# Performance work log

Hardware: AMD Instinct MI355X
Metric: run time of the kernel (lower is better)

## Reference

```python
import math
import jax, jax.numpy as jnp
from jax import lax

D_MODEL = 2048
BATCH = 16
SEQ = 2048
DEPTH = 2

CHUNK = 64
Q_BLOCK = 128
NORM_EPS = 1e-6
D_FF = ((8 * D_MODEL // 3 + 127) // 128) * 128

RET_WIDTH = D_MODEL // 2
RET_HEADS = 4
RET_HEAD_DIM = RET_WIDTH // RET_HEADS
RET_THETA = 10000.0

SSM_WIDTH = D_MODEL - RET_WIDTH
SSM_GROUP = 16
SSM_GROUPS = SSM_WIDTH // SSM_GROUP
SSM_STATE = 64
DT_MIN = 1e-3
DT_MAX = 1e-1

DIFF_HEAD_DIM = 128
DIFF_HEADS = D_MODEL // (2 * DIFF_HEAD_DIM)
ROPE_THETA = 500000.0
ROPE_FRAC = 4

N_EVEN = (DEPTH + 1) // 2
N_ODD = DEPTH // 2


def rms_norm(x, g):
    xf = x.astype(jnp.float32)
    y = xf * lax.rsqrt(jnp.mean(xf * xf, axis=-1, keepdims=True) + NORM_EPS)
    return (y * g.astype(jnp.float32)).astype(x.dtype)


def head_rms(x):
    xf = x.astype(jnp.float32)
    return (xf * lax.rsqrt(jnp.mean(xf * xf, axis=-1, keepdims=True) + NORM_EPS)).astype(x.dtype)


def swiglu(x, w_gate, w_up, w_down):
    return (jax.nn.silu(x @ w_gate) * (x @ w_up)) @ w_down


def rope_tables(seq, rot_dim, theta):
    inv = 1.0 / (theta ** (jnp.arange(0, rot_dim, 2, dtype=jnp.float32) / rot_dim))
    ang = jnp.arange(seq, dtype=jnp.float32)[:, None] * inv[None, :]
    return jnp.cos(ang), jnp.sin(ang)


def apply_rotary(x, cos, sin):
    half = cos.shape[-1]
    c = cos[:, None, :].astype(x.dtype)
    s = sin[:, None, :].astype(x.dtype)
    x1 = x[..., :half]
    x2 = x[..., half:2 * half]
    return jnp.concatenate([x1 * c - x2 * s, x2 * c + x1 * s, x[..., 2 * half:]], axis=-1)


def retention(q, k, v):
    b, s, h, d = q.shape
    nc = s // CHUNK
    dt = q.dtype
    log_g = jnp.log(1.0 - 2.0 ** (-5.0 - jnp.arange(h, dtype=jnp.float32)))
    idx = jnp.arange(CHUNK, dtype=jnp.float32)
    intra_decay = jnp.exp(log_g[:, None, None] * jnp.abs(idx[:, None] - idx[None, :])).astype(dt)
    q_decay = jnp.exp(log_g[None, :] * (idx[:, None] + 1.0)).astype(dt)[None, :, :, None]
    k_decay = jnp.exp(log_g[None, :] * (CHUNK - 1.0 - idx[:, None])).astype(dt)[None, :, :, None]
    chunk_decay = jnp.exp(log_g * CHUNK).astype(dt)[None, :, None, None]
    k = k * (d ** -0.5)
    qc = q.reshape(b, nc, CHUNK, h, d)
    kc = k.reshape(b, nc, CHUNK, h, d)
    vc = v.reshape(b, nc, CHUNK, h, d)
    scores = jnp.einsum('bnihd,bnjhd->bnhij', qc, kc) * intra_decay
    intra = jnp.einsum('bnhij,bnjhd->bnihd', scores, vc)

    def step(state, xs):
        q_i, k_i, v_i = xs
        inter = jnp.einsum('bihd,bhde->bihe', q_i * q_decay, state)
        state = state * chunk_decay + jnp.einsum('bjhd,bjhe->bhde', k_i * k_decay, v_i)
        return state, inter

    xs = (jnp.moveaxis(qc, 1, 0), jnp.moveaxis(kc, 1, 0), jnp.moveaxis(vc, 1, 0))
    _, inter = lax.scan(step, jnp.zeros((b, h, d, d), dt), xs)
    out = intra + jnp.moveaxis(inter, 0, 1)
    return out.reshape(b, s, h, d)


def s5_block(u, lam_re, lam_im, log_step, b_re, b_im, c_re, c_im, d_skip, w_glu, b_glu):
    bsz, s, _ = u.shape
    dt = u.dtype
    ug = u.reshape(bsz, s, SSM_GROUPS, SSM_GROUP)
    f32 = jnp.float32
    step = jnp.exp(log_step.astype(f32))[:, None]
    lr = lam_re.astype(f32)
    li = lam_im.astype(f32)
    mag = jnp.exp(lr * step)
    a_re = mag * jnp.cos(li * step)
    a_im = mag * jnp.sin(li * step)
    den = lr * lr + li * li
    nr = a_re - 1.0
    f_re = (nr * lr + a_im * li) / den
    f_im = (a_im * lr - nr * li) / den
    br = b_re.astype(f32)
    bi = b_im.astype(f32)
    bb_re = (f_re[..., None] * br - f_im[..., None] * bi).astype(dt)
    bb_im = (f_re[..., None] * bi + f_im[..., None] * br).astype(dt)
    x_re = jnp.einsum('bsgp,gnp->bsgn', ug, bb_re)
    x_im = jnp.einsum('bsgp,gnp->bsgn', ug, bb_im)
    shape = (1, s, SSM_GROUPS, SSM_STATE)
    a_re_s = jnp.broadcast_to(a_re.astype(dt)[None, None], shape)
    a_im_s = jnp.broadcast_to(a_im.astype(dt)[None, None], shape)

    def combine(left, right):
        ar1, ai1, br1, bi1 = left
        ar2, ai2, br2, bi2 = right
        return (ar1 * ar2 - ai1 * ai2,
                ar1 * ai2 + ai1 * ar2,
                ar2 * br1 - ai2 * bi1 + br2,
                ar2 * bi1 + ai2 * br1 + bi2)

    _, _, h_re, h_im = lax.associative_scan(combine, (a_re_s, a_im_s, x_re, x_im), axis=1)
    y = (jnp.einsum('bsgn,gpn->bsgp', h_re, c_re) - jnp.einsum('bsgn,gpn->bsgp', h_im, c_im))
    y = y.reshape(bsz, s, SSM_WIDTH) + d_skip * u
    z = jax.nn.gelu(y)
    return z * jax.nn.sigmoid(z @ w_glu + b_glu)


def retention_s5_mixer(h, w_in, w_out, lam_re, lam_im, log_step, b_re, b_im, c_re, c_im,
                       d_skip, w_glu, b_glu, ret_cos, ret_sin):
    b, s, _ = h.shape
    proj = h @ w_in
    q, k, v, g, u = jnp.split(proj, [RET_WIDTH, 2 * RET_WIDTH, 3 * RET_WIDTH, 4 * RET_WIDTH], axis=-1)
    q = apply_rotary(q.reshape(b, s, RET_HEADS, RET_HEAD_DIM), ret_cos, ret_sin)
    k = apply_rotary(k.reshape(b, s, RET_HEADS, RET_HEAD_DIM), ret_cos, ret_sin)
    v = v.reshape(b, s, RET_HEADS, RET_HEAD_DIM)
    y_a = head_rms(retention(q, k, v)).reshape(b, s, RET_WIDTH) * jax.nn.silu(g)
    y_b = s5_block(u, lam_re, lam_im, log_step, b_re, b_im, c_re, c_im, d_skip, w_glu, b_glu)
    return jnp.concatenate([y_a, y_b], axis=-1) @ w_out


def diff_attention(h, w_qkv, w_out, lq1, lk1, lq2, lk2, subln, cos, sin, lambda_init):
    b, s, _ = h.shape
    q, k, v = jnp.split(h @ w_qkv, 3, axis=-1)
    q = apply_rotary(q.reshape(b, s, 2 * DIFF_HEADS, DIFF_HEAD_DIM), cos, sin)
    k = apply_rotary(k.reshape(b, s, 2 * DIFF_HEADS, DIFF_HEAD_DIM), cos, sin)
    q = q.reshape(b, s, DIFF_HEADS, 2, DIFF_HEAD_DIM)
    k = k.reshape(b, s, DIFF_HEADS, 2, DIFF_HEAD_DIM)
    v = v.reshape(b, s, DIFF_HEADS, 2 * DIFF_HEAD_DIM)
    f32 = jnp.float32
    lam = (jnp.exp(jnp.sum(lq1.astype(f32) * lk1.astype(f32)))
           - jnp.exp(jnp.sum(lq2.astype(f32) * lk2.astype(f32))) + lambda_init)
    scale = DIFF_HEAD_DIM ** -0.5
    neg = jnp.finfo(f32).min
    outs = []
    for blk in range(s // Q_BLOCK):
        q0 = blk * Q_BLOCK
        kv_end = q0 + Q_BLOCK
        qb = q[:, q0:kv_end]
        kb = k[:, :kv_end]
        vb = v[:, :kv_end]
        sc = jnp.einsum('bqhcd,bkhcd->bhcqk', qb, kb).astype(f32) * scale
        q_chunk = jnp.arange(q0, kv_end) // CHUNK
        k_chunk = jnp.arange(kv_end) // CHUNK
        sc = jnp.where(q_chunk[:, None] >= k_chunk[None, :], sc, neg)
        p = jax.nn.softmax(sc, axis=-1)
        attn = p[:, :, 0] - lam * p[:, :, 1]
        outs.append(jnp.einsum('bhqk,bkhe->bqhe', attn.astype(v.dtype), vb))
    o = jnp.concatenate(outs, axis=1)
    o = rms_norm(o, subln) * (1.0 - lambda_init)
    return o.reshape(b, s, D_MODEL) @ w_out


def setup_inputs(seed: int = 0) -> dict:
    key = jax.random.key(seed)
    ks = jax.random.split(key, 32)
    f32 = jnp.float32
    D = D_MODEL

    def nrm(k, shape, scale):
        return jax.random.normal(k, shape, f32) * scale

    n_idx = jnp.arange(SSM_STATE, dtype=f32)
    return {
        "x": jax.random.normal(ks[0], (BATCH, SEQ, D), f32),
        "ffn_norm": 1.0 + nrm(ks[1], (DEPTH, 2, D), 0.01),
        "ffn_w_gate": nrm(ks[2], (DEPTH, 2, D, D_FF), D ** -0.5),
        "ffn_w_up": nrm(ks[3], (DEPTH, 2, D, D_FF), D ** -0.5),
        "ffn_w_down": nrm(ks[4], (DEPTH, 2, D_FF, D), D_FF ** -0.5),
        "mix_norm": 1.0 + nrm(ks[5], (DEPTH, D), 0.01),
        "ab_w_in": nrm(ks[6], (N_EVEN, D, 4 * RET_WIDTH + SSM_WIDTH), D ** -0.5),
        "ab_w_out": nrm(ks[7], (N_EVEN, RET_WIDTH + SSM_WIDTH, D), (RET_WIDTH + SSM_WIDTH) ** -0.5),
        "ssm_lambda_re": -0.5 + nrm(ks[8], (N_EVEN, SSM_GROUPS, SSM_STATE), 0.01),
        "ssm_lambda_im": math.pi * n_idx + nrm(ks[9], (N_EVEN, SSM_GROUPS, SSM_STATE), 0.01),
        "ssm_log_step": jax.random.uniform(ks[10], (N_EVEN, SSM_GROUPS), f32,
                                           math.log(DT_MIN), math.log(DT_MAX)),
        "ssm_b_re": nrm(ks[11], (N_EVEN, SSM_GROUPS, SSM_STATE, SSM_GROUP), (2 * SSM_GROUP) ** -0.5),
        "ssm_b_im": nrm(ks[12], (N_EVEN, SSM_GROUPS, SSM_STATE, SSM_GROUP), (2 * SSM_GROUP) ** -0.5),
        "ssm_c_re": nrm(ks[13], (N_EVEN, SSM_GROUPS, SSM_GROUP, SSM_STATE), SSM_STATE ** -0.5),
        "ssm_c_im": nrm(ks[14], (N_EVEN, SSM_GROUPS, SSM_GROUP, SSM_STATE), SSM_STATE ** -0.5),
        "ssm_d": nrm(ks[15], (N_EVEN, SSM_WIDTH), 1.0),
        "ssm_w_glu": nrm(ks[16], (N_EVEN, SSM_WIDTH, SSM_WIDTH), SSM_WIDTH ** -0.5),
        "ssm_b_glu": nrm(ks[17], (N_EVEN, SSM_WIDTH), 0.01),
        "c_w_qkv": nrm(ks[18], (N_ODD, D, 3 * D), D ** -0.5),
        "c_w_out": nrm(ks[19], (N_ODD, D, D), D ** -0.5),
        "c_lambda_q1": nrm(ks[20], (N_ODD, DIFF_HEAD_DIM), 0.1),
        "c_lambda_k1": nrm(ks[21], (N_ODD, DIFF_HEAD_DIM), 0.1),
        "c_lambda_q2": nrm(ks[22], (N_ODD, DIFF_HEAD_DIM), 0.1),
        "c_lambda_k2": nrm(ks[23], (N_ODD, DIFF_HEAD_DIM), 0.1),
        "c_subln": 1.0 + nrm(ks[24], (N_ODD, 2 * DIFF_HEAD_DIM), 0.01),
        "final_norm": 1.0 + nrm(ks[25], (D,), 0.01),
    }


def reference(x, ffn_norm, ffn_w_gate, ffn_w_up, ffn_w_down, mix_norm, ab_w_in, ab_w_out,
              ssm_lambda_re, ssm_lambda_im, ssm_log_step, ssm_b_re, ssm_b_im, ssm_c_re, ssm_c_im,
# ... rest of the reference not shown
```

## Files before the change

kernel.hip:

```cpp
#include <hip/hip_runtime.h>
#include <hip/hip_cooperative_groups.h>
#include <cstdio>
#include <cstdint>
namespace cg = cooperative_groups;

#define LAS __attribute__((address_space(3)))
typedef unsigned short bf16_t;
typedef unsigned long long u64_t;
constexpr float SSQ_FIX = 16777216.0f, SSQ_INV = 1.0f / 16777216.0f;
typedef short bf16x8 __attribute__((ext_vector_type(8)));
typedef short s16x4 __attribute__((ext_vector_type(4)));
typedef float f32x4 __attribute__((ext_vector_type(4)));
typedef float f32x16 __attribute__((ext_vector_type(16)));
typedef unsigned u32x4 __attribute__((ext_vector_type(4)));
typedef unsigned u32x2 __attribute__((ext_vector_type(2)));

#ifndef MK_PER_PHASE
#define MK_PER_PHASE 0
#endif

constexpr int TT = 32768, SEQ = 2048, DM = 2048, DFF = 5504, NGU = 2 * DFF;
constexpr int PW = 5120, QW = 6144;
constexpr float EPS = 1e-6f;
constexpr float LAMBDA_INIT = 0.35550906759f;
constexpr float QSCALE = 0.08838834764831845f * 1.4426950408889634f;

constexpr size_t MiB = 1u << 20;
constexpr size_t WS_CTL = 0;
constexpr size_t WS_RCOS = 1 * MiB, WS_RSIN = 2 * MiB, WS_ACOS = 3 * MiB, WS_ASIN = 3 * MiB + 128 * 1024, WS_S5A = 3 * MiB + 512 * 1024, WS_S5BB = 4 * MiB;
constexpr size_t WS_W = 8 * MiB;
constexpr size_t SZ_WGU = (size_t)NGU * DM * 2, SZ_WD = (size_t)DM * DFF * 2;
constexpr size_t WS_WGU = WS_W, WS_WD = WS_WGU + 4 * SZ_WGU, WS_WIN = WS_WD + 4 * SZ_WD, WS_WOUT = WS_WIN + (size_t)PW * DM * 2,
                 WS_WGLU = WS_WOUT + (size_t)DM * DM * 2, WS_WQKV = WS_WGLU + (size_t)1024 * 1024 * 2, WS_WCO = WS_WQKV + (size_t)QW * DM * 2,
                 WS_WEND = WS_WCO + (size_t)DM * DM * 2;
constexpr size_t WS_XN = 328 * MiB;
constexpr size_t WS_BIG = 456 * MiB;
constexpr size_t WS_Z = WS_BIG + (size_t)TT * PW * 2;
constexpr size_t WS_YC = WS_BIG + (size_t)TT * QW * 2;
constexpr size_t WS_END = WS_YC + (size_t)TT * DM * 2;
constexpr size_t WS_SSQ = 5 * MiB;
static_assert(WS_WEND <= WS_XN && WS_XN + (size_t)TT * DM * 2 <= WS_BIG && WS_Z + (size_t)TT * 1024 * 2 <= WS_END, "ws map");

constexpr int LDS_BYTES = 147456;

namespace pg8 {
constexpr int BM = 256, BK = 64, HALF = 128, HTB = HALF * BK * 2, STAGE_BYTES = 8 * HTB, NXCD = 8, WGM = 8;
__host__ __device__ __forceinline__ int lds_byte(int r, int c) { const int st = (r >> 4) * 2 + (c >> 5), rr = r & 15, cc = c & 31, ob = rr * 64 + cc * 2; return st * 1024 + (ob ^ (((ob >> 9) & 1) << 5)); }
__host__ __device__ __forceinline__ void stage_rc(int b, int& R, int& C) { const int st = b / 1024, sb = b % 1024, swz = sb ^ (((sb >> 9) & 1) << 5); R = (st >> 1) * 16 + swz / 64; C = (st & 1) * 32 + (swz % 64) / 2; }
__host__ __device__ __forceinline__ int perm32(int rho) { const int n = rho >> 4, i = rho & 15; return 8 * (i >> 2) + 4 * n + (i & 3); }
struct Unit { int pm, pn; };
struct Gemm { const bf16_t* A; const bf16_t* Bt; int M, N, K; };
struct StaticOrder {
    int nM, nN, nwg, G, c;
    __host__ __device__ void init(int M, int N, int G_, int c_) { nM = M / BM; nN = N / BM; nwg = nM * nN; G = G_; c = c_; }
    __host__ __device__ bool next(int i, Unit& u) const {
        const long L = (long)i * G + c; if (L >= nwg) return false;
        int wgid = (int)L; { const int q = nwg / NXCD, r = nwg % NXCD, xcd = wgid % NXCD, off = wgid / NXCD; wgid = (xcd < r ? xcd * (q + 1) : r * (q + 1) + (xcd - r) * q) + off; }
        const int nig = WGM * nN, gid = wgid / nig, fm = gid * WGM, gsz = (nM - fm) < WGM ? (nM - fm) : WGM;
        u.pm = fm + ((wgid % nig) % gsz); u.pn = (wgid % nig) / gsz; return true;
    }
    __device__ __forceinline__ void a_ready(const Unit&) const {}
    __device__ __forceinline__ void done(const Unit&) const {}
};
__device__ __forceinline__ unsigned cvt_pk_bf16(float lo, float hi) { unsigned r; asm volatile("v_cvt_pk_bf16_f32 %0, %1, %2" : "=v"(r) : "v"(lo), "v"(hi)); return r; }

template <class Epi, class Sched, bool ALIGN_EPI = false, bool SP2 = false>
__device__ __forceinline__ void gemm_phase(LAS unsigned char* lds, const Gemm g, const Sched S, const Epi E) {
    const int tid = threadIdx.x, wid = __builtin_amdgcn_readfirstlane(tid >> 6), lane = tid & 63, wr = wid >> 2, wc = wid & 3, fr = lane & 15, fq = lane >> 4;
    const int K = g.K, nt = K / BK;
    unsigned voffA[2], voffB[2];
#pragma unroll
    for (int i = 0; i < 2; ++i) { int R, C; stage_rc(tid * 16 + i * 8192, R, C); const int Rb = Epi::PERM ? ((R & ~31) + perm32(R & 31)) : R;
        voffA[i] = (unsigned)(R * K + C) * 2u; voffB[i] = (unsigned)(Rb * K + C) * 2u; }
    const size_t kstep = (size_t)(BK * 2);
    const size_t hstep = (size_t)HALF * K * 2;
    const size_t tstep = 2 * hstep;
    const unsigned ldsw = (unsigned)wid * 1024u;
    const int aoff = lds_byte(wr * 64 + fr, fq * 8), boff = lds_byte(wc * 32 + fr, fq * 8);
#define PG8_SA(b, h) (((b) * 2 + (h)) * HTB)
#define PG8_SB(b, h) ((4 + (b) * 2 + (h)) * HTB)
#define PG8_STAGE(bufoff, gbase, voff) do { _Pragma("unroll") for (int _i = 0; _i < 2; ++_i) \
// ... 236 lines not shown
            for (int m = 0; m < 4; ++m) {
                const int row = u.pm * 256 + ai * 128 + wr * 64 + m * 16 + fr;
                const float sc = sc0 * __builtin_amdgcn_rsqf(rsv[ai][m] * (1.0f / DM) + EPS);
                const f32x4 c = cv[ai][m], s = sv[ai][m];
#pragma unroll
                for (int bj = 0; bj < 2; ++bj) {
                    const f32x4 x0 = acc[ai][bj][m][0], x1 = acc[ai][bj][m][1];
                    const f32x4 n0 = (x0 * c - x1 * s) * sc, n1 = (x1 * c + x0 * s) * sc;
                    bf16_t* p = O + (size_t)row * QW + col0 + bj * 128;
                    u32x2 w0; w0.x = cvt_pk_bf16(n0[0], n0[1]); w0.y = cvt_pk_bf16(n0[2], n0[3]); *(u32x2*)p = w0;
                    u32x2 w1; w1.x = cvt_pk_bf16(n1[0], n1[1]); w1.y = cvt_pk_bf16(n1[2], n1[3]); *(u32x2*)(p + 16) = w1;
                }
            }
    }
};
struct EpiGlu {
    static constexpr bool PERM = true, AFTER_DRAIN = false;
    const bf16_t* Z; const float* bias; bf16_t* Y;
    __device__ __forceinline__ void operator()(const f32x4 (&acc)[2][2][4][2], const Unit& u, int wr, int wc, int fr, int fq) const {
        const int row0 = u.pm * 256 + wr * 64 + fr, col0 = u.pn * 256 + wc * 32 + 8 * fq;
#pragma unroll
        for (int bj = 0; bj < 2; ++bj) {
            const f32x4 bv0 = *(const f32x4*)(bias + col0 + bj * 128), bv1 = *(const f32x4*)(bias + col0 + bj * 128 + 4);
            u32x4 zz[2][4];
#pragma unroll
            for (int ai = 0; ai < 2; ++ai)
#pragma unroll
                for (int m = 0; m < 4; ++m) zz[ai][m] = *(const u32x4*)(Z + (size_t)(row0 + ai * 128 + m * 16) * 1024 + col0 + bj * 128);
#pragma unroll
            for (int ai = 0; ai < 2; ++ai)
#pragma unroll
                for (int m = 0; m < 4; ++m) {
                    const int row = row0 + ai * 128 + m * 16;
                    const u32x4 z4 = zz[ai][m];
                    const f32x4 v0 = acc[ai][bj][m][0] + bv0, v1 = acc[ai][bj][m][1] + bv1;
                    u32x4 w;
                    w.x = cvt_pk_bf16(bflo(z4.x) * fast_sigmoid(v0[0]), bfhi(z4.x) * fast_sigmoid(v0[1]));
                    w.y = cvt_pk_bf16(bflo(z4.y) * fast_sigmoid(v0[2]), bfhi(z4.y) * fast_sigmoid(v0[3]));
                    w.z = cvt_pk_bf16(bflo(z4.z) * fast_sigmoid(v1[0]), bfhi(z4.z) * fast_sigmoid(v1[1]));
                    w.w = cvt_pk_bf16(bflo(z4.w) * fast_sigmoid(v1[2]), bfhi(z4.w) * fast_sigmoid(v1[3]));
                    *(u32x4*)(Y + (size_t)row * DM + 1024 + col0 + bj * 128) = w;
                }
        }
    }
};

template <class Epi>
__device__ __forceinline__ void run_gemm(LAS unsigned char* lds, const bf16_t* A, const bf16_t* Bt, int M, int N, int K, const Epi E) {
    pg8::Gemm g{A, Bt, M, N, K}; pg8::StaticOrder S; S.init(M, N, (int)gridDim.x, (int)blockIdx.x);
    pg8::gemm_phase<Epi, pg8::StaticOrder, true, true>(lds, g, S, E);
}

__device__ __forceinline__ void conv_matrix(const float* __restrict__ W, bf16_t* __restrict__ WT, int K, int N, int mode, const float* __restrict__ gain, LAS float* scr, int gw, int NGW, int lane) {
    const int nblk = N / 32, nitems = (K / 64) * nblk;
    for (int item = gw; item < nitems; item += NGW) {
        const int kb = item / nblk, nb = item % nblk, k0 = 64 * kb, n0 = 32 * nb;
#pragma unroll 8
        for (int i = 0; i < 32; ++i) { const int kk = 2 * i + (lane >> 5); const float gk = gain ? gain[k0 + kk] : 1.0f; scr[kk * 33 + (lane & 31)] = W[(size_t)(k0 + kk) * N + n0 + (lane & 31)] * gk; }
        asm volatile("s_waitcnt lgkmcnt(0)" ::: "memory");
        const int c = lane & 7;
        const int rbase = (mode == 0) ? n0 : ((n0 >> 7) * 256 + (n0 & 127) + (mode == 2 ? 128 : 0));
#pragma unroll
        for (int j = 0; j < 4; ++j) { const int n = (lane >> 3) + 8 * j; const LAS float* s = scr + (8 * c) * 33 + n;
            u32x4 o; o.x = pk2(s[0 * 33], s[1 * 33]); o.y = pk2(s[2 * 33], s[3 * 33]); o.z = pk2(s[4 * 33], s[5 * 33]); o.w = pk2(s[6 * 33], s[7 * 33]);
            *(u32x4*)(WT + (size_t)(rbase + n) * K + k0 + 8 * c) = o; }
        asm volatile("s_waitcnt lgkmcnt(0)" ::: "memory");
    }
}

template <bool TO_BF16>
__device__ __forceinline__ void rmsnorm_phase(const float* in, const float* __restrict__ g, bf16_t* outb, float* outf, int gw, int NGW, int lane) {
    f32x4 gv[8];
#pragma unroll
    for (int j = 0; j < 8; ++j) gv[j] = ((const f32x4*)g)[lane + 64 * j];
    for (int row = gw; row < TT; row += NGW) {
        const f32x4* xr = (const f32x4*)(in + (size_t)row * DM) + lane;
        f32x4 v[8]; float ss = 0.f;
#pragma unroll
        for (int j = 0; j < 8; ++j) { v[j] = xr[64 * j]; ss += (v[j][0] * v[j][0] + v[j][1] * v[j][1]) + (v[j][2] * v[j][2] + v[j][3] * v[j][3]); }
        const float rs = 1.0f / sqrtf(wave_sum(ss) * (1.0f / DM) + EPS);
#pragma unroll
        for (int j = 0; j < 8; ++j) {
            const f32x4 y = v[j] * rs * gv[j];
            if constexpr (TO_BF16) { u32x2 w; w.x = pk2(y[0], y[1]); w.y = pk2(y[2], y[3]); *((u32x2*)(outb + (size_t)row * DM) + lane + 64 * j) = w; }
            else { *((f32x4*)(outf + (size_t)row * DM) + lane + 64 * j) = y; }
        }
    }
}

__device__ __forceinline__ void cast_phase(const float* in, bf16_t* outb, u64_t* ssq, int gw, int NGW, int lane) {
    for (int row = gw; row < TT; row += NGW) {
        const f32x4* xr = (const f32x4*)(in + (size_t)row * DM) + lane;
        f32x4 v[8]; float ss = 0.f;
#pragma unroll
        for (int j = 0; j < 8; ++j) { v[j] = xr[64 * j]; ss += (v[j][0] * v[j][0] + v[j][1] * v[j][1]) + (v[j][2] * v[j][2] + v[j][3] * v[j][3]); }
        ss = wave_sum(ss);
        if (lane == 0) ssq[row] = (u64_t)(ss * SSQ_FIX);
#pragma unroll
        for (int j = 0; j < 8; ++j) { u32x2 w; w.x = pk2(v[j][0], v[j][1]); w.y = pk2(v[j][2], v[j][3]); *((u32x2*)(outb + (size_t)row * DM) + lane + 64 * j) = w; }
    }
}

__device__ __forceinline__ void tables_phase(unsigned char* ws, const float* const* in_unused, const float* lam_re, const float* lam_im, const float* log_step, const float* b_re, const float* b_im,
                                             const float* lq1, const float* lk1, const float* lq2, const float* lk2, int gtid, int NT_) {
    float* rcos = (float*)(ws + WS_RCOS); float* rsin = (float*)(ws + WS_RSIN); float* acos_ = (float*)(ws + WS_ACOS); float* asin_ = (float*)(ws + WS_ASIN);
    float* s5a = (float*)(ws + WS_S5A); float* s5bb = (float*)(ws + WS_S5BB);
    for (int i = gtid; i < SEQ * 128; i += NT_) {
        const int pos = i >> 7, f = i & 127;
        const float inv = (float)exp2(-((double)(2 * f) / 256.0) * 13.287712379549449);
        const float ang = (float)pos * inv; double s, c; sincos_d((double)ang, s, c); rcos[i] = (float)c; rsin[i] = (float)s;
    }
    for (int i = gtid; i < SEQ * 16; i += NT_) {
        const int pos = i >> 4, f = i & 15;
        const float inv = (float)exp2(-((double)(2 * f) / 32.0) * 18.931568569324174);
        const float ang = (float)pos * inv; double s, c; sincos_d((double)ang, s, c); acos_[i] = (float)c; asin_[i] = (float)s;
    }
    for (int i = gtid; i < 64 * 64; i += NT_) {
        const int g = i >> 6;
        const double step = exp((double)log_step[g]), lr = (double)lam_re[i], li = (double)lam_im[i];
        const double mag = exp(lr * step); double s, c; sincos_d(li * step, s, c);
        const double are = mag * c, aim = mag * s, den = lr * lr + li * li, nr = are - 1.0;
        const double fre = (nr * lr + aim * li) / den, fim = (aim * lr - nr * li) / den;
        s5a[2 * i] = (float)are; s5a[2 * i + 1] = (float)aim;
        for (int p = 0; p < 16; ++p) { const double br = (double)b_re[i * 16 + p], bi = (double)b_im[i * 16 + p];
            s5bb[(size_t)i * 32 + p] = (float)(fre * br - fim * bi); s5bb[(size_t)i * 32 + 16 + p] = (float)(fre * bi + fim * br); }
    }
    if (gtid == 0) { float s1 = 0.f, s2 = 0.f; for (int i = 0; i < 128; ++i) { s1 += lq1[i] * lk1[i]; s2 += lq2[i] * lk2[i]; }
        ((float*)(ws + WS_CTL))[0] = expf(s1) - expf(s2) + LAMBDA_INIT; }
}

__device__ __forceinline__ void s5_phase(LAS unsigned char* lds, const unsigned char* ws, const bf16_t* proj, const float* c_re, const float* c_im, const float* dskip, bf16_t* z,
                                         int vcu, int G, int wave, int lane) {
    if (wave >= 4) return;
    const float* s5a = (const float*)(ws + WS_S5A); const float* s5bb = (const float*)(ws + WS_S5BB);
    LAS bf16_t* Hc = (LAS bf16_t*)(lds + wave * 8704);
    const int fr = lane & 15, fq = lane >> 4;
    for (int seq = vcu * 4 + wave; seq < 1024; seq += G * 4) {
        const int b = seq >> 6, g = seq & 63, n = lane;
        float bbre[16], bbim[16];
#pragma unroll
        for (int p = 0; p < 16; ++p) { bbre[p] = s5bb[(size_t)(g * 64 + n) * 32 + p]; bbim[p] = s5bb[(size_t)(g * 64 + n) * 32 + 16 + p]; }
        const float are = s5a[2 * (g * 64 + n)], aim = s5a[2 * (g * 64 + n) + 1];
        bf16x8 cf[4];
#pragma unroll
        for (int ks = 0; ks < 4; ++ks) { u32x4 w; unsigned* wp = (unsigned*)&w;
#pragma unroll
            for (int j2 = 0; j2 < 4; ++j2) { float v[2];
#pragma unroll
                for (int e = 0; e < 2; ++e) { const int k = 32 * ks + 8 * fq + 2 * j2 + e; v[e] = (k < 64) ? c_re[(size_t)(g * 16 + fr) * 64 + k] : -c_im[(size_t)(g * 16 + fr) * 64 + (k - 64)]; }
                wp[j2] = pk2(v[0], v[1]); }
            cf[ks] = __builtin_bit_cast(bf16x8, w); }
        const float dsk = dskip[g * 16 + fr];
        float hre = 0.f, him = 0.f;
        for (int ch = 0; ch < SEQ / 32; ++ch) {
            const size_t row0 = (size_t)b * SEQ + ch * 32;
            const bf16_t* up = proj + (row0 + (lane & 31)) * PW + 4096 + g * 16;
            const u32x4 ua = *(const u32x4*)up, ub = *(const u32x4*)(up + 8);
            float uf[16];
            uf[0] = bflo(ua.x); uf[1] = bfhi(ua.x); uf[2] = bflo(ua.y); uf[3] = bfhi(ua.y); uf[4] = bflo(ua.z); uf[5] = bfhi(ua.z); uf[6] = bflo(ua.w); uf[7] = bfhi(ua.w);
            uf[8] = bflo(ub.x); uf[9] = bfhi(ub.x); uf[10] = bflo(ub.y); uf[11] = bfhi(ub.y); uf[12] = bflo(ub.z); uf[13] = bfhi(ub.z); uf[14] = bflo(ub.w); uf[15] = bfhi(ub.w);
#pragma unroll
            for (int k = 0; k < 32; ++k) {
                float xr = 0.f, xi = 0.f;
#pragma unroll
                for (int p = 0; p < 16; ++p) { const float su = __builtin_bit_cast(float, __builtin_amdgcn_readlane(__builtin_bit_cast(int, uf[p]), k)); xr = fmaf(su, bbre[p], xr); xi = fmaf(su, bbim[p], xi); }
                const float nr = are * hre - aim * him + xr, ni = are * him + aim * hre + xi; hre = nr; him = ni;
                Hc[k * 136 + n] = (bf16_t)f2bf(hre); Hc[k * 136 + 64 + n] = (bf16_t)f2bf(him);
            }
#pragma unroll
            for (int sb = 0; sb < 2; ++sb) {
                f32x4 y = (f32x4){0.f, 0.f, 0.f, 0.f};
#pragma unroll
                for (int ks = 0; ks < 4; ++ks) { const bf16x8 hf = *(const LAS bf16x8*)(Hc + (16 * sb + fr) * 136 + 32 * ks + 8 * fq); y = __builtin_amdgcn_mfma_f32_16x16x32_bf16(hf, cf[ks], y, 0, 0, 0); }
#pragma unroll
                for (int i = 0; i < 4; ++i) { const size_t row = row0 + 16 * sb + 4 * fq + i;
                    const float uu = bf2f(proj[row * PW + 4096 + g * 16 + fr]); const float yy = y[i] + dsk * uu;
                    z[row * 1024 + g * 16 + fr] = (bf16_t)f2bf(gelu_tanh_f(yy)); }
            }
        }
    }
}

#define MF32(a, b, c) __builtin_amdgcn_mfma_f32_32x32x16_bf16((a), (b), (c), 0, 0, 0)
#define AT_WAITV(n) asm volatile("s_waitcnt vmcnt(" #n ")" ::: "memory")
#define AT_BAR() asm volatile("s_waitcnt lgkmcnt(0)\n\ts_barrier" ::: "memory")
__device__ __forceinline__ s16x4 vtr(const LAS unsigned char* p) { typedef short v4i16_t __attribute__((ext_vector_type(4))); return __builtin_bit_cast(s16x4, __builtin_amdgcn_ds_read_tr16_b64_v4i16((LAS v4i16_t*)p)); }
__device__ __forceinline__ int crow(int i, int h) { return (i & 3) + 8 * (i >> 2) + 4 * h; }

template <int MODE>
__device__ __forceinline__ void attn_unit(LAS unsigned char* lds, const bf16_t* src, const int pitch, const int kcol, const int vcol, const int b, const int h, const int ub,
                                          bf16_t* outp, const bf16_t* gsrc, const float* subln, const float lam) {
    constexpr int NKS = MODE ? 8 : 16, NDB = 4, ROWS = MODE ? 64 : 128;
    const int tid = threadIdx.x, lane = tid & 63, r = lane & 31, hh = lane >> 5;
    const int wid = __builtin_amdgcn_readfirstlane(tid >> 6);
    const int rg = MODE ? (wid & 1) : (wid & 3), vh = MODE ? ((wid >> 1) & 1) : (wid >> 2), cc = MODE ? (wid >> 2) : 0;
    const size_t rowbase = (size_t)b * SEQ; const int q0 = ub * ROWS, NT = MODE ? (ub + 1) : (2 * ub + 2);
    const int qrow = q0 + rg * 32 + r;
    AT_WAITV(0);
#define AT_ISSUE(t, buf) do { const bf16_t* gk_ = src + (rowbase + (size_t)(t) * 64) * pitch; int rv_ = r; asm volatile("" : "+v"(rv_)); \
        _Pragma("unroll") for (int i_ = 0; i_ < 4; ++i_) { const int c_ = wid * 4 + i_; const int row_ = c_ * 2 + hh; \
            const unsigned ok_ = (unsigned)(row_ * pitch + kcol + ((rv_ ^ (row_ & 15)) << 3)); \
            __builtin_amdgcn_global_load_lds((const unsigned*)(gk_ + ok_), (LAS unsigned*)(lds + (buf) * 65536 + c_ * 1024), 16, 0, 0); \
            const unsigned ov_ = (unsigned)(row_ * pitch + vcol + ((rv_ ^ ((row_ & 3) << 2)) << 3)); \
            __builtin_amdgcn_global_load_lds((const unsigned*)(gk_ + ov_), (LAS unsigned*)(lds + (buf) * 65536 + 32768 + c_ * 1024), 16, 0, 0); } } while (0)
    AT_ISSUE(0, 0);
    bf16x8 qf[NKS];
    { const bf16_t* qp = src + (rowbase + qrow) * pitch + h * 256 + cc * 128 + 8 * hh;
#pragma unroll
      for (int d0 = 0; d0 < NKS; ++d0) qf[d0] = *(const bf16x8*)(qp + 16 * d0); }
    f32x16 O[NDB];
#pragma unroll
    for (int db = 0; db < NDB; ++db)
#pragma unroll
        for (int i = 0; i < 16; ++i) O[db][i] = 0.f;
    float mrun = -1e30f, lrun = 0.f;
    const float lgam = __builtin_log2f(1.0f - __builtin_amdgcn_exp2f(-5.0f - (float)h));
    const int r15 = r & 15;
    const int kunit0 = cc * 16;
    const int q4 = (lane & 15) >> 2, p4 = lane & 3, blk16 = (lane >> 4) & 1;
// ... 96 lines not shown
        if (hh == 0) SS[wid * 32 + r] = ss;
        AT_BAR();
        if (cc == 0) {
            ss += SS[(wid ^ 2) * 32 + r];
            const float rs = (1.0f - LAMBDA_INIT) / sqrtf(ss * (1.0f / 256.0f) + EPS);
            bf16_t* op = outp + orow * DM + h * 256 + vh * 128 + 4 * hh;
            const float* slp = subln + vh * 128 + 4 * hh;
#pragma unroll
            for (int db = 0; db < NDB; ++db)
#pragma unroll
                for (int i4 = 0; i4 < 4; ++i4) { const int d = 32 * db + 8 * i4;
                    const f32x4 sl = *(const f32x4*)(slp + d);
                    u32x2 w; w.x = cvt_pk_bf16(O[db][4 * i4] * rs * sl[0], O[db][4 * i4 + 1] * rs * sl[1]); w.y = cvt_pk_bf16(O[db][4 * i4 + 2] * rs * sl[2], O[db][4 * i4 + 3] * rs * sl[3]);
                    *(u32x2*)(op + d) = w; }
        }
        AT_BAR();
    } else {
        float ss = 0.f;
#pragma unroll
        for (int db = 0; db < NDB; ++db)
#pragma unroll
            for (int i = 0; i < 16; ++i) ss += O[db][i] * O[db][i];
        ss += __shfl_xor(ss, 32);
        if (hh == 0) SS[wid * 32 + r] = ss;
        AT_BAR();
        ss += SS[(wid ^ 4) * 32 + r];
        const float rs = 1.0f / sqrtf(ss * (1.0f / 256.0f) + EPS);
        const bf16_t* gp = gsrc + orow * PW + 3072 + h * 256 + vh * 128 + 4 * hh;
        bf16_t* op = outp + orow * DM + h * 256 + vh * 128 + 4 * hh;
#pragma unroll
        for (int db = 0; db < NDB; ++db)
#pragma unroll
            for (int i4 = 0; i4 < 4; ++i4) { const int d = 32 * db + 8 * i4;
                const u32x2 gg = *(const u32x2*)(gp + d);
                u32x2 w; w.x = cvt_pk_bf16(O[db][4 * i4] * rs * silu_f(bflo(gg.x)), O[db][4 * i4 + 1] * rs * silu_f(bfhi(gg.x)));
                w.y = cvt_pk_bf16(O[db][4 * i4 + 2] * rs * silu_f(bflo(gg.y)), O[db][4 * i4 + 3] * rs * silu_f(bfhi(gg.y)));
                *(u32x2*)(op + d) = w; }
        AT_BAR();
    }
#undef AT_ISSUE
}

template <int MODE>
__device__ __forceinline__ void attn_phase(LAS unsigned char* lds, const bf16_t* src, int pitch, int kcol0, int vcol0, int nheads, bf16_t* outp, const bf16_t* gsrc, const float* subln, float lam, int vcu, int G) {
    constexpr int NU = MODE ? 32 : 16;
    const int npairs = 16 * nheads * (NU / 2);
    for (int pr = vcu; pr < npairs; pr += G) {
        const int bh = pr / (NU / 2), p = pr % (NU / 2), b = bh / nheads, h = bh % nheads;
        attn_unit<MODE>(lds, src, pitch, kcol0 + h * 256, vcol0 + h * 256, b, h, NU - 1 - p, outp, gsrc, subln, lam);
        attn_unit<MODE>(lds, src, pitch, kcol0 + h * 256, vcol0 + h * 256, b, h, p, outp, gsrc, subln, lam);
    }
}

struct Params { const float* in[26]; float* out; unsigned char* ws; int lo, hi; };
constexpr int NPHASE = 17;

__global__ void __launch_bounds__(512) fwd_megakernel(Params P) {
    extern __shared__ __attribute__((aligned(16))) unsigned char lds_raw[];
    LAS unsigned char* lds = (LAS unsigned char*)lds_raw;
    const int tid = threadIdx.x, lane = tid & 63, wave = __builtin_amdgcn_readfirstlane(tid >> 6);
    const int G = gridDim.x, bx = blockIdx.x;
    const int vcu = (G % 8 == 0) ? (bx % 8) * (G / 8) + bx / 8 : bx;
    const int gw = vcu * 8 + wave, NGW = G * 8;
    unsigned char* ws = P.ws;
    float* out = P.out;
    bf16_t* Wgu = (bf16_t*)(ws + WS_WGU); bf16_t* Wd = (bf16_t*)(ws + WS_WD); bf16_t* Win = (bf16_t*)(ws + WS_WIN); bf16_t* Wout = (bf16_t*)(ws + WS_WOUT);
    bf16_t* Wglu = (bf16_t*)(ws + WS_WGLU); bf16_t* Wqkv = (bf16_t*)(ws + WS_WQKV); bf16_t* Wco = (bf16_t*)(ws + WS_WCO);
    bf16_t* XN = (bf16_t*)(ws + WS_XN); bf16_t* BIG = (bf16_t*)(ws + WS_BIG); bf16_t* ZB = (bf16_t*)(ws + WS_Z);
    const float* x = P.in[0]; const float* ffn_norm = P.in[1]; const float* mix_norm = P.in[5];
#if MK_PER_PHASE
#define SYNC(k) do { } while (0)
#else
    cg::grid_group grid = cg::this_grid();
#define SYNC(k) do { if (P.lo <= (k) && (k) + 1 < P.hi) grid.sync(); } while (0)
#endif
#ifndef DUPMASK
#define DUPMASK 0u
#endif
#define IN(k) (P.lo <= (k) && (k) < P.hi)
#define REP(k) for (int rep_ = 0; rep_ < (((DUPMASK >> (k)) & 1u) ? 2 : 1); ++rep_)

    u64_t* SSQ = (u64_t*)(ws + WS_SSQ);
    bf16_t* YC = (bf16_t*)(ws + WS_YC);
    const float* rcos = (const float*)(ws + WS_RCOS); const float* rsin = (const float*)(ws + WS_RSIN);
    const float* acos_ = (const float*)(ws + WS_ACOS); const float* asin_ = (const float*)(ws + WS_ASIN);
    if (IN(0)) REP(0) {
        LAS float* scr = (LAS float*)(lds + wave * 16384);
        const size_t gsz = (size_t)DM * DFF;
#pragma unroll 1
        for (int i = 0; i < 4; ++i) {
            conv_matrix(P.in[2] + i * gsz, Wgu + (size_t)i * NGU * DM, DM, DFF, 1, ffn_norm + i * DM, scr, gw, NGW, lane);
            conv_matrix(P.in[3] + i * gsz, Wgu + (size_t)i * NGU * DM, DM, DFF, 2, ffn_norm + i * DM, scr, gw, NGW, lane);
            conv_matrix(P.in[4] + i * gsz, Wd + (size_t)i * DM * DFF, DFF, DM, 0, nullptr, scr, gw, NGW, lane);
        }
        conv_matrix(P.in[6], Win, DM, PW, 0, mix_norm, scr, gw, NGW, lane);
        conv_matrix(P.in[7], Wout, DM, DM, 0, nullptr, scr, gw, NGW, lane);
        conv_matrix(P.in[16], Wglu, 1024, 1024, 0, nullptr, scr, gw, NGW, lane);
        conv_matrix(P.in[18], Wqkv, DM, QW, 0, mix_norm + DM, scr, gw, NGW, lane);
        conv_matrix(P.in[19], Wco, DM, DM, 0, nullptr, scr, gw, NGW, lane);
        tables_phase(ws, nullptr, P.in[8], P.in[9], P.in[10], P.in[11], P.in[12], P.in[20], P.in[21], P.in[22], P.in[23], vcu * 512 + tid, G * 512);
        for (int i = vcu * 512 + tid; i < 5 * TT; i += G * 512) SSQ[TT + i] = 0ull;
        cast_phase(x, XN, SSQ, gw, NGW, lane);
    }
    SYNC(0);
    if (IN(1)) { run_gemm(lds, XN, Wgu, TT, NGU, DM, EpiSwiglu{BIG, DFF, SSQ}); if ((DUPMASK >> 1) & 1u) { run_gemm(lds, XN, Wgu, TT, NGU, DM, EpiSwiglu{BIG, DFF, SSQ}); } }
    SYNC(1);
    if (IN(2)) run_gemm(lds, BIG, Wd, TT, DM, DFF, EpiResid<true, false, 1>{x, nullptr, XN, SSQ + 1 * TT});
    if (IN(2) && ((DUPMASK >> 2) & 1u)) run_gemm(lds, BIG, Wd, TT, DM, DFF, EpiResid<false, false, 2>{nullptr, nullptr, XN, nullptr});
    SYNC(2);
    if (IN(3)) { run_gemm(lds, XN, Win, TT, PW, DM, EpiWin{BIG, rcos, rsin, SSQ + 1 * TT}); if ((DUPMASK >> 3) & 1u) { run_gemm(lds, XN, Win, TT, PW, DM, EpiWin{BIG, rcos, rsin, SSQ + 1 * TT}); } }
    SYNC(3);
    if (IN(4)) REP(4) {
#ifndef NO_A0
        attn_phase<0>(lds, BIG, PW, 1024, 2048, 4, YC, BIG, nullptr, 0.f, vcu, G);
#endif
#ifndef NO_S5
        s5_phase(lds, ws, BIG, P.in[13], P.in[14], P.in[15], ZB, vcu, G, wave, lane);
#endif
    }
    SYNC(4);
    if (IN(5)) run_gemm(lds, ZB, Wglu, TT, 1024, 1024, EpiGlu{ZB, P.in[17], YC});
    SYNC(5);
    if (IN(6)) run_gemm(lds, YC, Wout, TT, DM, DM, EpiResid<false, false, 0>{nullptr, nullptr, XN, SSQ + 2 * TT});
    if (IN(6) && ((DUPMASK >> 6) & 1u)) run_gemm(lds, YC, Wout, TT, DM, DM, EpiResid<false, false, 2>{nullptr, nullptr, XN, nullptr});
    SYNC(6);
    if (IN(7)) { run_gemm(lds, XN, Wgu + (size_t)1 * NGU * DM, TT, NGU, DM, EpiSwiglu{BIG, DFF, SSQ + 2 * TT}); if ((DUPMASK >> 7) & 1u) { run_gemm(lds, XN, Wgu + (size_t)1 * NGU * DM, TT, NGU, DM, EpiSwiglu{BIG, DFF, SSQ + 2 * TT}); } }
    SYNC(7);
    if (IN(8)) run_gemm(lds, BIG, Wd + (size_t)1 * DM * DFF, TT, DM, DFF, EpiResid<false, false, 1>{nullptr, nullptr, XN, SSQ + 3 * TT});
    if (IN(8) && ((DUPMASK >> 8) & 1u)) run_gemm(lds, BIG, Wd + (size_t)1 * DM * DFF, TT, DM, DFF, EpiResid<false, false, 2>{nullptr, nullptr, XN, nullptr});
    SYNC(8);
    if (IN(9)) { run_gemm(lds, XN, Wgu + (size_t)2 * NGU * DM, TT, NGU, DM, EpiSwiglu{BIG, DFF, SSQ + 3 * TT}); if ((DUPMASK >> 9) & 1u) { run_gemm(lds, XN, Wgu + (size_t)2 * NGU * DM, TT, NGU, DM, EpiSwiglu{BIG, DFF, SSQ + 3 * TT}); } }
    SYNC(9);
    if (IN(10)) run_gemm(lds, BIG, Wd + (size_t)2 * DM * DFF, TT, DM, DFF, EpiResid<false, false, 1>{nullptr, nullptr, XN, SSQ + 4 * TT});
    if (IN(10) && ((DUPMASK >> 10) & 1u)) run_gemm(lds, BIG, Wd + (size_t)2 * DM * DFF, TT, DM, DFF, EpiResid<false, false, 2>{nullptr, nullptr, XN, nullptr});
    SYNC(10);
    if (IN(11)) { run_gemm(lds, XN, Wqkv, TT, QW, DM, EpiQkv{BIG, acos_, asin_, SSQ + 4 * TT}); if ((DUPMASK >> 11) & 1u) { run_gemm(lds, XN, Wqkv, TT, QW, DM, EpiQkv{BIG, acos_, asin_, SSQ + 4 * TT}); } }
    SYNC(11);
#ifndef NO_A1
    if (IN(12)) REP(12) { const float lam = ((const float*)(ws + WS_CTL))[0]; attn_phase<1>(lds, BIG, QW, 2048, 4096, 8, YC, nullptr, P.in[24], lam, vcu, G); }
#endif
    SYNC(12);
    if (IN(13)) run_gemm(lds, YC, Wco, TT, DM, DM, EpiResid<false, false, 0>{nullptr, nullptr, XN, SSQ + 5 * TT});
    if (IN(13) && ((DUPMASK >> 13) & 1u)) run_gemm(lds, YC, Wco, TT, DM, DM, EpiResid<false, false, 2>{nullptr, nullptr, XN, nullptr});
    SYNC(13);
    if (IN(14)) { run_gemm(lds, XN, Wgu + (size_t)3 * NGU * DM, TT, NGU, DM, EpiSwiglu{BIG, DFF, SSQ + 5 * TT}); if ((DUPMASK >> 14) & 1u) { run_gemm(lds, XN, Wgu + (size_t)3 * NGU * DM, TT, NGU, DM, EpiSwiglu{BIG, DFF, SSQ + 5 * TT}); } }
    SYNC(14);
    if (IN(15)) run_gemm(lds, BIG, Wd + (size_t)3 * DM * DFF, TT, DM, DFF, EpiResid<false, true, 1>{nullptr, out, XN, nullptr});
    if (IN(15) && ((DUPMASK >> 15) & 1u)) run_gemm(lds, BIG, Wd + (size_t)3 * DM * DFF, TT, DM, DFF, EpiResid<false, false, 2>{nullptr, nullptr, XN, nullptr});
    SYNC(15);
    if (IN(16)) rmsnorm_phase<false>(out, P.in[25], nullptr, out, gw, NGW, lane);
#undef IN
#undef SYNC
}

extern "C" void kernel_launch(void* const* d_in, const int* in_sizes, int n_in, void* d_out, int out_size, void* d_ws, size_t ws_size, hipStream_t stream) {
    static int grid = 0;
    if (grid == 0) {
        if (n_in != 26 || out_size != TT * DM || ws_size < WS_END) { fprintf(stderr, "kernel_launch: unexpected shapes (n_in %d, out %d, ws %zu < %zu)\n", n_in, out_size, ws_size, (size_t)WS_END); grid = -1; return; }
        int dev = 0, cus = 0, per_cu = 0;
        hipGetDevice(&dev); hipDeviceGetAttribute(&cus, hipDeviceAttributeMultiprocessorCount, dev);
        if (hipFuncSetAttribute((const void*)fwd_megakernel, hipFuncAttributeMaxDynamicSharedMemorySize, LDS_BYTES) != hipSuccess) { fprintf(stderr, "kernel_launch: hipFuncSetAttribute failed\n"); grid = -1; return; }
        if (hipOccupancyMaxActiveBlocksPerMultiprocessor(&per_cu, (const void*)fwd_megakernel, 512, LDS_BYTES) != hipSuccess || per_cu < 1) { fprintf(stderr, "kernel_launch: occupancy query says %d\n", per_cu); per_cu = 1; }
        (void)hipGetLastError();
        grid = cus * per_cu;
        fprintf(stderr, "kernel_launch: grid %d (cus %d x %d)\n", grid, cus, per_cu);
    }
    if (grid < 0) return;
    Params p{};
    for (int i = 0; i < 26; ++i) p.in[i] = (const float*)d_in[i];
    p.out = (float*)d_out; p.ws = (unsigned char*)d_ws;
#if MK_PER_PHASE
    for (int k = 0; k < NPHASE; ++k) { p.lo = k; p.hi = k + 1; hipLaunchKernelGGL(fwd_megakernel, dim3(grid), dim3(512), LDS_BYTES, stream, p); }
#else
    p.lo = 0; p.hi = NPHASE;
    void* args[] = {&p};
    hipError_t e = hipLaunchCooperativeKernel((const void*)fwd_megakernel, dim3(grid), dim3(512), args, LDS_BYTES, stream);
    if (e != hipSuccess) fprintf(stderr, "cooperative launch failed: %s (grid %d)\n", hipGetErrorString(e), grid);
#endif
}
```

Before: 11.29 ms.

## Replace grid.sync with hierarchical per-XCD barrier; widen weight conversion tiles; pack S5 FMAs

Replaces cooperative grid.sync for every phase after the first with a custom two-level barrier. Each XCD counts its arrivals locally, and one leader per XCD then joins a top-level counter. The counters sit in workspace and are zeroed by a memset on each launch. The weight conversion now handles 64x64 tiles with a readlane-broadcast gain, and the S5 input FMA pair is packed into a two-wide vector FMA. The custom barrier adds spin-timeout logic and relies on XCC id registers, which carries correctness risk. It also adds a debug loop of extra grid syncs gated by DUPMASK.

```diff
diff --git a/kernel.hip b/kernel.hip
--- a/kernel.hip
+++ b/kernel.hip
@@ -11,6 +11,7 @@
 typedef short bf16x8 __attribute__((ext_vector_type(8)));
 typedef short s16x4 __attribute__((ext_vector_type(4)));
 typedef float f32x4 __attribute__((ext_vector_type(4)));
+typedef float f32x2 __attribute__((ext_vector_type(2)));
 typedef float f32x16 __attribute__((ext_vector_type(16)));
 typedef unsigned u32x4 __attribute__((ext_vector_type(4)));
 typedef unsigned u32x2 __attribute__((ext_vector_type(2)));
@@ -26,7 +27,7 @@
 constexpr float QSCALE = 0.08838834764831845f * 1.4426950408889634f;
 
 constexpr size_t MiB = 1u << 20;
-constexpr size_t WS_CTL = 0;
+constexpr size_t WS_CTL = 0, WS_BAR = 4096, BAR_BYTES = 16384;
 constexpr size_t WS_RCOS = 1 * MiB, WS_RSIN = 2 * MiB, WS_ACOS = 3 * MiB, WS_ASIN = 3 * MiB + 128 * 1024, WS_S5A = 3 * MiB + 512 * 1024, WS_S5BB = 4 * MiB;
 constexpr size_t WS_W = 8 * MiB;
 constexpr size_t SZ_WGU = (size_t)NGU * DM * 2, SZ_WD = (size_t)DM * DFF * 2;
@@ -369,17 +370,20 @@
 }
 
 __device__ __forceinline__ void conv_matrix(const float* __restrict__ W, bf16_t* __restrict__ WT, int K, int N, int mode, const float* __restrict__ gain, LAS float* scr, int gw, int NGW, int lane) {
-    const int nblk = N / 32, nitems = (K / 64) * nblk;
+    const int nblk = N / 64, nitems = (K / 64) * nblk;
     for (int item = gw; item < nitems; item += NGW) {
-        const int kb = item / nblk, nb = item % nblk, k0 = 64 * kb, n0 = 32 * nb;
-#pragma unroll 8
-        for (int i = 0; i < 32; ++i) { const int kk = 2 * i + (lane >> 5); const float gk = gain ? gain[k0 + kk] : 1.0f; scr[kk * 33 + (lane & 31)] = W[(size_t)(k0 + kk) * N + n0 + (lane & 31)] * gk; }
+        const int kb = item / nblk, nb = item % nblk, k0 = 64 * kb, n0 = 64 * nb;
+        const float gv = gain ? gain[k0 + lane] : 1.0f;
+        const float* wp = W + (size_t)k0 * N + n0 + lane;
+#pragma unroll
+        for (int i = 0; i < 64; ++i) { const float v = wp[(size_t)i * N];
+            scr[i * 65 + lane] = v * __builtin_bit_cast(float, __builtin_amdgcn_readlane(__builtin_bit_cast(int, gv), i)); }
         asm volatile("s_waitcnt lgkmcnt(0)" ::: "memory");
-        const int c = lane & 7;
+        const int c = lane & 7, ns = lane >> 3;
         const int rbase = (mode == 0) ? n0 : ((n0 >> 7) * 256 + (n0 & 127) + (mode == 2 ? 128 : 0));
 #pragma unroll
-        for (int j = 0; j < 4; ++j) { const int n = (lane >> 3) + 8 * j; const LAS float* s = scr + (8 * c) * 33 + n;
-            u32x4 o; o.x = pk2(s[0 * 33], s[1 * 33]); o.y = pk2(s[2 * 33], s[3 * 33]); o.z = pk2(s[4 * 33], s[5 * 33]); o.w = pk2(s[6 * 33], s[7 * 33]);
+        for (int j = 0; j < 8; ++j) { const int n = ns + 8 * j; const LAS float* sp = scr + (8 * c) * 65 + n;
+            u32x4 o; o.x = pk2(sp[0 * 65], sp[1 * 65]); o.y = pk2(sp[2 * 65], sp[3 * 65]); o.z = pk2(sp[4 * 65], sp[5 * 65]); o.w = pk2(sp[6 * 65], sp[7 * 65]);
             *(u32x4*)(WT + (size_t)(rbase + n) * K + k0 + 8 * c) = o; }
         asm volatile("s_waitcnt lgkmcnt(0)" ::: "memory");
     }
@@ -478,10 +482,11 @@
             uf[8] = bflo(ub.x); uf[9] = bfhi(ub.x); uf[10] = bflo(ub.y); uf[11] = bfhi(ub.y); uf[12] = bflo(ub.z); uf[13] = bfhi(ub.z); uf[14] = bflo(ub.w); uf[15] = bfhi(ub.w);
 #pragma unroll
             for (int k = 0; k < 32; ++k) {
-                float xr = 0.f, xi = 0.f;
-#pragma unroll
-                for (int p = 0; p < 16; ++p) { const float su = __builtin_bit_cast(float, __builtin_amdgcn_readlane(__builtin_bit_cast(int, uf[p]), k)); xr = fmaf(su, bbre[p], xr); xi = fmaf(su, bbim[p], xi); }
-                const float nr = are * hre - aim * him + xr, ni = are * him + aim * hre + xi; hre = nr; him = ni;
+                f32x2 xx = (f32x2){0.f, 0.f};
+#pragma unroll
+                for (int p = 0; p < 16; ++p) { const float su = __builtin_bit_cast(float, __builtin_amdgcn_readlane(__builtin_bit_cast(int, uf[p]), k));
+                    xx = __builtin_elementwise_fma((f32x2){su, su}, (f32x2){bbre[p], bbim[p]}, xx); }
+                const float nr = are * hre - aim * him + xx[0], ni = are * him + aim * hre + xx[1]; hre = nr; him = ni;
                 Hc[k * 136 + n] = (bf16_t)f2bf(hre); Hc[k * 136 + 64 + n] = (bf16_t)f2bf(him);
             }
 #pragma unroll
@@ -684,6 +689,67 @@
     }
 }
 
+#define XB_TMO      128
+#define XB_XCNT(j)  (256  + 64 * (j))
+#define XB_XSUB(j)  (1280 + 64 * (j))
+#define XB_XGEN(j)  (2304 + 64 * (j))
+#define XB_TOP      3328
+#define XB_TOPGEN   3392
+#define XCD_BAR_WORDS 3456
+#define XB_SPIN_CAP (1u << 18)
+__device__ __forceinline__ unsigned xb_ld(unsigned* p)              { return __hip_atomic_load(p, __ATOMIC_RELAXED, __HIP_MEMORY_SCOPE_AGENT); }
+__device__ __forceinline__ unsigned xb_add(unsigned* p, unsigned v) { return __hip_atomic_fetch_add(p, v, __ATOMIC_RELAXED, __HIP_MEMORY_SCOPE_AGENT); }
+__device__ __forceinline__ unsigned xb_xcc_id() { return (unsigned)__builtin_amdgcn_s_getreg((3 << 11) | 20) & 0xFu; }
+#define XB_SPIN(cond, bar) do { unsigned _sp = 0; while (cond) { __builtin_amdgcn_s_sleep(1); \
+    if ((++_sp & 255u) == 0u) { if (xb_ld(&(bar)[XB_TMO])) break; if (_sp > XB_SPIN_CAP) { atomicAdd(&(bar)[XB_TMO], 1u); break; } } } } while (0)
+struct XcdBarrier { unsigned* bar; unsigned x; volatile LAS unsigned* st; };
+__device__ __forceinline__ XcdBarrier xcd_barrier_post(unsigned* bar, volatile LAS unsigned* st) {
+    XcdBarrier b; b.bar = bar; b.x = xb_xcc_id(); b.st = st;
+    if (threadIdx.x == 0) (void)xb_add(&bar[XB_XCNT(b.x)], 1u);
+    return b;
+}
+__device__ __forceinline__ void xcd_barrier_complete(unsigned* bar, unsigned x, unsigned& nloc, unsigned& nx) {
+    const unsigned G = gridDim.x * gridDim.y * gridDim.z;
+    unsigned sum, cnt, mine, sp = 0u;
+    for (;;) {
+        sum = 0u; cnt = 0u; mine = 0u;
+#pragma unroll
+        for (unsigned j = 0; j < 16; ++j) { const unsigned c = xb_ld(&bar[XB_XCNT(j)]); sum += c; cnt += (c > 0u) ? 1u : 0u; mine = (j == x) ? c : mine; }
+        if (sum == G) break;
+        __builtin_amdgcn_s_sleep(1);
+        if ((++sp & 255u) == 0u) { if (xb_ld(&bar[XB_TMO])) break; if (sp > XB_SPIN_CAP) { atomicAdd(&bar[XB_TMO], 1u); break; } }
+    }
+    nloc = mine > 0u ? mine : 1u; nx = cnt > 0u ? cnt : 1u;
+}
+__device__ __forceinline__ void xcd_barrier(const XcdBarrier& b) {
+    asm volatile("s_waitcnt vmcnt(0)" ::: "memory");
+    __syncthreads();
+    if (threadIdx.x == 0) {
+        unsigned* bar = b.bar;
+        __builtin_amdgcn_s_waitcnt(0);
+        unsigned nloc = b.st[0], nx = b.st[1];
+        if (nloc == 0u) { xcd_barrier_complete(bar, b.x, nloc, nx); b.st[0] = nloc; b.st[1] = nx; }
+        const unsigned old = xb_add(&bar[XB_XSUB(b.x)], 1u);
+        const unsigned gen = old / nloc;
+        if (old + 1u == (gen + 1u) * nloc) {
+            __builtin_amdgcn_fence(__ATOMIC_RELEASE, "agent");
+            asm volatile("s_waitcnt vmcnt(0)" ::: "memory");
+            const unsigned og = xb_add(&bar[XB_TOP], 1u);
+            const unsigned tg = og / nx;
+            if (og + 1u == (tg + 1u) * nx) xb_add(&bar[XB_TOPGEN], 1u);
+            else XB_SPIN(xb_ld(&bar[XB_TOPGEN]) == tg, bar);
+            __builtin_amdgcn_fence(__ATOMIC_ACQUIRE, "agent");
+            xb_add(&bar[XB_XGEN(b.x)], 1u);
+            asm volatile("s_waitcnt vmcnt(0)" ::: "memory");
+        } else {
+            XB_SPIN(xb_ld(&bar[XB_XGEN(b.x)]) == gen, bar);
+            __builtin_amdgcn_fence(__ATOMIC_ACQUIRE, "agent");
+            asm volatile("s_waitcnt vmcnt(0)" ::: "memory");
+        }
+    }
+    __syncthreads();
+}
+
 struct Params { const float* in[26]; float* out; unsigned char* ws; int lo, hi; };
 constexpr int NPHASE = 17;
 
@@ -704,7 +770,10 @@
 #define SYNC(k) do { } while (0)
 #else
     cg::grid_group grid = cg::this_grid();
-#define SYNC(k) do { if (P.lo <= (k) && (k) + 1 < P.hi) grid.sync(); } while (0)
+    { volatile LAS unsigned* st0 = (volatile LAS unsigned*)(lds + 139264); if (tid < 2) st0[tid] = 0u; }
+    __syncthreads();
+    const XcdBarrier xbar = xcd_barrier_post((unsigned*)(ws + WS_BAR), (volatile LAS unsigned*)(lds + 139264));
+#define SYNC(k) do { if (P.lo <= (k) && (k) + 1 < P.hi) { if ((k) == 0) grid.sync(); else xcd_barrier(xbar); } } while (0)
 #endif
 #ifndef DUPMASK
 #define DUPMASK 0u
@@ -717,7 +786,7 @@
     const float* rcos = (const float*)(ws + WS_RCOS); const float* rsin = (const float*)(ws + WS_RSIN);
     const float* acos_ = (const float*)(ws + WS_ACOS); const float* asin_ = (const float*)(ws + WS_ASIN);
     if (IN(0)) REP(0) {
-        LAS float* scr = (LAS float*)(lds + wave * 16384);
+        LAS float* scr = (LAS float*)(lds + wave * 16640);
         const size_t gsz = (size_t)DM * DFF;
 #pragma unroll 1
         for (int i = 0; i < 4; ++i) {
@@ -735,6 +804,9 @@
         cast_phase(x, XN, SSQ, gw, NGW, lane);
     }
     SYNC(0);
+#if !MK_PER_PHASE
+    if ((DUPMASK >> 20) & 1u) { for (int q_ = 0; q_ < 32; ++q_) grid.sync(); }
+#endif
     if (IN(1)) { run_gemm(lds, XN, Wgu, TT, NGU, DM, EpiSwiglu{BIG, DFF, SSQ}); if ((DUPMASK >> 1) & 1u) { run_gemm(lds, XN, Wgu, TT, NGU, DM, EpiSwiglu{BIG, DFF, SSQ}); } }
     SYNC(1);
     if (IN(2)) run_gemm(lds, BIG, Wd, TT, DM, DFF, EpiResid<true, false, 1>{x, nullptr, XN, SSQ + 1 * TT});
@@ -798,6 +870,7 @@
         fprintf(stderr, "kernel_launch: grid %d (cus %d x %d)\n", grid, cus, per_cu);
     }
     if (grid < 0) return;
+    if (hipMemsetAsync((char*)d_ws + WS_BAR, 0, BAR_BYTES, stream) != hipSuccess) { fprintf(stderr, "kernel_launch: hipMemsetAsync failed\n"); return; }
     Params p{};
     for (int i = 0; i < 26; ++i) p.in[i] = (const float*)d_in[i];
     p.out = (float*)d_out; p.ws = (unsigned char*)d_ws;
```

Result: faster. 10.99 ms (-2.6%).
